# Kernel tuning notes

Measured on AMD Instinct MI355X. Metric: run time of the kernel, lower is better.

## Reference

```python
"""Two-layer interleaved hybrid streaming-encoder trunk (chunk-causal, CHUNK = 64).

Layer i uses token mixer (i mod 2): layer 0 = multi-scale retention (RetNet,
chunkwise-recurrent form), layer 1 = Mamba-2 SSD mixer (grouped B/C, causal
depthwise conv, SiLU gate, chunked scan). Every layer is followed by a dense
squared-ReLU MLP. Every sub-layer uses sandwich RMSNorm:
    h = h + RMSNorm_post(sublayer(RMSNorm_pre(h))).

Inputs : x (BATCH, SEQ, D_MODEL) float32 plus per-layer parameters (stacked on a
         leading layer axis per parameter family).
Output : (BATCH, SEQ, D_MODEL).
"""
import math
import jax, jax.numpy as jnp
from jax import lax

D_MODEL = 2048
BATCH = 2
SEQ = 8192
DEPTH = 2

CHUNK = 64
N_MIXERS = 2
N_RET_LAYERS = (DEPTH + 1) // 2
N_SSD_LAYERS = DEPTH // 2
RMS_EPS = 1e-6

RET_HEAD_DK = 256
RET_HEADS = D_MODEL // RET_HEAD_DK
RET_QK = RET_HEADS * RET_HEAD_DK
RET_HEAD_DV = 2 * RET_HEAD_DK
RET_V = RET_HEADS * RET_HEAD_DV
RET_IN = 2 * RET_QK + 2 * RET_V
ROPE_BASE = 10000.0
GN_EPS = 1e-5

SSD_EXPAND = 2
SSD_D_INNER = SSD_EXPAND * D_MODEL
SSD_HEADDIM = 64
SSD_HEADS = SSD_D_INNER // SSD_HEADDIM
SSD_GROUPS = 8
SSD_HEADS_PER_GROUP = SSD_HEADS // SSD_GROUPS
SSD_STATE = 128
SSD_CONV_W = 4
SSD_CONV_DIM = SSD_D_INNER + 2 * SSD_GROUPS * SSD_STATE
SSD_IN = SSD_D_INNER + SSD_CONV_DIM + SSD_HEADS
SSD_NORM_GROUPS = SSD_GROUPS

D_FF = 4 * D_MODEL


def rms_norm(x, w):
    xf = x.astype(jnp.float32)
    y = xf * lax.rsqrt(jnp.mean(xf * xf, axis=-1, keepdims=True) + RMS_EPS)
    return (y * w.astype(jnp.float32)).astype(x.dtype)


def to_chunks(t):
    b, s = t.shape[:2]
    return jnp.moveaxis(t.reshape(b, s // CHUNK, CHUNK, *t.shape[2:]), 1, 0)


def from_chunks(t):
    t = jnp.moveaxis(t, 0, 1)
    return t.reshape(t.shape[0], t.shape[1] * t.shape[2], *t.shape[3:])


def rotary(t, pos):
    half = t.shape[-1] // 2
    inv_freq = ROPE_BASE ** (-jnp.arange(half, dtype=jnp.float32) / half)
    ang = pos.astype(jnp.float32)[:, None] * inv_freq[None, :]
    cos = jnp.cos(ang)[None, :, None, :]
    sin = jnp.sin(ang)[None, :, None, :]
    t1, t2 = t[..., :half], t[..., half:]
    return jnp.concatenate([t1 * cos - t2 * sin, t1 * sin + t2 * cos], axis=-1)


def retention_mixer(u, w_in, gn_w, w_out):
    """Multi-scale retention, chunkwise-recurrent, chunk-causal.
    Within a chunk: decay gamma^|n-m| (whole chunk visible); across chunks the
    standard RetNet recurrence R_i = gamma^B R_{i-1} + K^T (V * zeta)."""
    b, s, _ = u.shape
    f32 = jnp.float32
    proj = u @ w_in
    q, k, v, g = jnp.split(proj, [RET_QK, 2 * RET_QK, 2 * RET_QK + RET_V], axis=-1)
    pos = jnp.arange(s)
    q = rotary(q.astype(f32).reshape(b, s, RET_HEADS, RET_HEAD_DK), pos)
    k = rotary(k.astype(f32).reshape(b, s, RET_HEADS, RET_HEAD_DK), pos) * (RET_HEAD_DK ** -0.5)
    v = v.astype(f32).reshape(b, s, RET_HEADS, RET_HEAD_DV)

    log_gamma = jnp.log1p(-jnp.exp2(-5.0 - jnp.arange(RET_HEADS, dtype=f32)))
    idx = jnp.arange(CHUNK, dtype=f32)
    dist = jnp.abs(idx[:, None] - idx[None, :])
    dmat = jnp.exp(dist[None] * log_gamma[:, None, None])
    xi = jnp.exp((idx[:, None] + 1.0) * log_gamma[None, :])
    zeta = jnp.exp((CHUNK - 1.0 - idx)[:, None] * log_gamma[None, :])
    chunk_decay = jnp.exp(CHUNK * log_gamma)

    def step(state, inp):
        qc, kc, vc = inp
        scores = jnp.einsum('blhd,bmhd->bhlm', qc, kc) * dmat[None]
        inner = jnp.einsum('bhlm,bmhv->blhv', scores, vc)
        cross = jnp.einsum('blhd,bhdv->blhv', qc, state) * xi[None, :, :, None]
        state = state * chunk_decay[None, :, None, None] + jnp.einsum(
            'bmhd,bmhv->bhdv', kc * zeta[None, :, :, None], vc)
        return state, inner + cross

    state0 = jnp.zeros((b, RET_HEADS, RET_HEAD_DK, RET_HEAD_DV), f32)
    _, o = lax.scan(step, state0, (to_chunks(q), to_chunks(k), to_chunks(v)))
    o = from_chunks(o)
    mu = jnp.mean(o, axis=-1, keepdims=True)
    var = jnp.mean(jnp.square(o - mu), axis=-1, keepdims=True)
    o = ((o - mu) * lax.rsqrt(var + GN_EPS)).reshape(b, s, RET_V) * gn_w.astype(f32)
    y = jax.nn.silu(g.astype(f32)) * o
    return y.astype(u.dtype) @ w_out


def causal_depthwise_conv(t, w, bias):
    s = t.shape[1]
    width = w.shape[0]
    tp = jnp.pad(t, ((0, 0), (width - 1, 0), (0, 0)))
    out = bias[None, None, :]
    for tap in range(width):
        out = out + tp[:, tap:tap + s, :] * w[tap][None, None, :]
    return out


def ssd_mixer(u, w_in, conv_w, conv_b, dt_bias, a_log, d_skip, norm_w, w_out):
    """Mamba-2 SSD mixer with grouped B/C, chunked scan over CHUNK-frame chunks."""
    b, s, _ = u.shape
    f32 = jnp.float32
    G, R, P, N = SSD_GROUPS, SSD_HEADS_PER_GROUP, SSD_HEADDIM, SSD_STATE
    proj = u @ w_in
    z, xbc, dt = jnp.split(proj, [SSD_D_INNER, SSD_D_INNER + SSD_CONV_DIM], axis=-1)
    xbc = jax.nn.silu(causal_depthwise_conv(xbc, conv_w, conv_b))
    xs, bm, cm = jnp.split(xbc, [SSD_D_INNER, SSD_D_INNER + G * N], axis=-1)
    xs = xs.astype(f32).reshape(b, s, G, R, P)
    bm = bm.astype(f32).reshape(b, s, G, N)
    cm = cm.astype(f32).reshape(b, s, G, N)
    dt = jax.nn.softplus(dt.astype(f32) + dt_bias.astype(f32)).reshape(b, s, G, R)
    a = -jnp.exp(a_log.astype(f32)).reshape(G, R)
    da = dt * a[None, None]
    xdt = xs * dt[..., None]
    tril = jnp.tril(jnp.ones((CHUNK, CHUNK), dtype=bool))

    def step(state, inp):
        xc, ac, bc, cc = inp
        acum = jnp.cumsum(ac, axis=1)
        seg = acum[:, :, None] - acum[:, None, :]
        lmat = jnp.exp(jnp.where(tril[None, :, :, None, None], seg, -jnp.inf))
        cb = jnp.einsum('blgn,bsgn->blsg', cc, bc)
        y_diag = jnp.einsum('blsgr,bsgrp->blgrp', cb[..., None] * lmat, xc)
        y_off = jnp.einsum('blgn,bgrpn->blgrp', cc, state) * jnp.exp(acum)[..., None]
        decay_to_end = jnp.exp(acum[:, -1:] - acum)
        state = state * jnp.exp(acum[:, -1])[..., None, None] + jnp.einsum(
            'bsgn,bsgrp->bgrpn', bc, xc * decay_to_end[..., None])
        return state, y_diag + y_off

    state0 = jnp.zeros((b, G, R, P, N), f32)
    _, ys = lax.scan(step, state0, (to_chunks(xdt), to_chunks(da), to_chunks(bm), to_chunks(cm)))
    y = from_chunks(ys) + d_skip.astype(f32).reshape(G, R)[None, None, :, :, None] * xs
    y = y.reshape(b, s, SSD_D_INNER) * jax.nn.silu(z.astype(f32))
    yg = y.reshape(b, s, SSD_NORM_GROUPS, SSD_D_INNER // SSD_NORM_GROUPS)
    yg = yg * lax.rsqrt(jnp.mean(yg * yg, axis=-1, keepdims=True) + RMS_EPS)
    y = yg.reshape(b, s, SSD_D_INNER) * norm_w.astype(f32)
    return y.astype(u.dtype) @ w_out


def sq_relu_mlp(u, w_up, w_down):
    h = jax.nn.relu(u @ w_up)
    return (h * h) @ w_down


def setup_inputs(seed: int = 0) -> dict:
    key = jax.random.key(seed)
    ks = jax.random.split(key, 20)
    f32 = jnp.float32

    def nrm(k, shape, scale):
        return jax.random.normal(k, shape, f32) * scale

    def gain(k, shape):
        return 1.0 + 0.05 * jax.random.normal(k, shape, f32)

    x = jax.random.normal(ks[0], (BATCH, SEQ, D_MODEL), f32)
    norm_mix_pre = gain(ks[1], (DEPTH, D_MODEL))
    norm_mix_post = gain(ks[2], (DEPTH, D_MODEL))
    norm_ffn_pre = gain(ks[3], (DEPTH, D_MODEL))
    norm_ffn_post = gain(ks[4], (DEPTH, D_MODEL))

    ret_w_in = nrm(ks[5], (N_RET_LAYERS, D_MODEL, RET_IN), D_MODEL ** -0.5)
    ret_gn_w = gain(ks[6], (N_RET_LAYERS, RET_V))
    ret_w_out = nrm(ks[7], (N_RET_LAYERS, RET_V, D_MODEL), RET_V ** -0.5)

    ssd_w_in = nrm(ks[8], (N_SSD_LAYERS, D_MODEL, SSD_IN), D_MODEL ** -0.5)
    ssd_conv_w = nrm(ks[9], (N_SSD_LAYERS, SSD_CONV_W, SSD_CONV_DIM), SSD_CONV_W ** -0.5)
    ssd_conv_b = nrm(ks[10], (N_SSD_LAYERS, SSD_CONV_DIM), 0.02)
    dt0 = jnp.exp(jax.random.uniform(ks[11], (N_SSD_LAYERS, SSD_HEADS), f32,
                                     math.log(1e-3), math.log(1e-1)))
    ssd_dt_bias = dt0 + jnp.log(-jnp.expm1(-dt0))
    ssd_a_log = jnp.log(jax.random.uniform(ks[12], (N_SSD_LAYERS, SSD_HEADS), f32, 1.0, 16.0))
    ssd_d = gain(ks[13], (N_SSD_LAYERS, SSD_HEADS))
    ssd_norm_w = gain(ks[14], (N_SSD_LAYERS, SSD_D_INNER))
    ssd_w_out = nrm(ks[15], (N_SSD_LAYERS, SSD_D_INNER, D_MODEL), SSD_D_INNER ** -0.5)

    mlp_w_up = nrm(ks[16], (DEPTH, D_MODEL, D_FF), D_MODEL ** -0.5)
    mlp_w_down = nrm(ks[17], (DEPTH, D_FF, D_MODEL), D_FF ** -0.5)

    return {"x": x,
            "norm_mix_pre": norm_mix_pre, "norm_mix_post": norm_mix_post,
            "norm_ffn_pre": norm_ffn_pre, "norm_ffn_post": norm_ffn_post,
            "ret_w_in": ret_w_in, "ret_gn_w": ret_gn_w, "ret_w_out": ret_w_out,
            "ssd_w_in": ssd_w_in, "ssd_conv_w": ssd_conv_w, "ssd_conv_b": ssd_conv_b,
            "ssd_dt_bias": ssd_dt_bias, "ssd_a_log": ssd_a_log, "ssd_d": ssd_d,
            "ssd_norm_w": ssd_norm_w, "ssd_w_out": ssd_w_out,
            "mlp_w_up": mlp_w_up, "mlp_w_down": mlp_w_down}


def reference(x, norm_mix_pre, norm_mix_post, norm_ffn_pre, norm_ffn_post,
              ret_w_in, ret_gn_w, ret_w_out,
              ssd_w_in, ssd_conv_w, ssd_conv_b, ssd_dt_bias, ssd_a_log, ssd_d,
              ssd_norm_w, ssd_w_out, mlp_w_up, mlp_w_down):
    h = x
    for i in range(DEPTH):
        j = i // N_MIXERS
        u = rms_norm(h, norm_mix_pre[i])
        if i % N_MIXERS == 0:
            m = retention_mixer(u, ret_w_in[j], ret_gn_w[j], ret_w_out[j])
        else:
            m = ssd_mixer(u, ssd_w_in[j], ssd_conv_w[j], ssd_conv_b[j], ssd_dt_bias[j],
                          ssd_a_log[j], ssd_d[j], ssd_norm_w[j], ssd_w_out[j])
        h = h + rms_norm(m, norm_mix_post[i])
        u = rms_norm(h, norm_ffn_pre[i])
        h = h + rms_norm(sq_relu_mlp(u, mlp_w_up[i], mlp_w_down[i]), norm_ffn_post[i])
    return h
```

## Files before the change

kernel.hip:

```cpp
#include <hip/hip_runtime.h>
#include <hip/hip_cooperative_groups.h>
#include <cstdio>
namespace cg = cooperative_groups;

#define LAS __attribute__((address_space(3)))
typedef unsigned short bf16_t;
typedef short bf16x8 __attribute__((ext_vector_type(8)));
typedef short s16x4 __attribute__((ext_vector_type(4)));
typedef float f32x4 __attribute__((ext_vector_type(4)));
typedef float f32x2 __attribute__((ext_vector_type(2)));
typedef unsigned u32x4 __attribute__((ext_vector_type(4)));
typedef unsigned u32x2 __attribute__((ext_vector_type(2)));

constexpr int T = 16384, DM = 2048, SEQ = 8192;
constexpr int RIN = 12288;
constexpr int SIN = 10304, SINP = 10496;
constexpr int DFF = 8192;
constexpr int NTHREADS = 512;
constexpr int LDS_STAGE = 131072;
constexpr int LDS_BYTES = LDS_STAGE + 16;

constexpr size_t OFF_WA = 0;
constexpr size_t OFF_WB = 50331648;
constexpr size_t OFF_ACT = OFF_WB + 33554432;
// ... 424 lines not shown
            {
                bf16_t* ob = vb + (size_t)(c * 64) * RIN + c2 * 16 + fr;
#pragma unroll
                for (int j = 0; j < 4; ++j) { const int l = lm * 16 + fq * 4 + j; ob[(size_t)l * RIN] = (bf16_t)f2bf(aI[j] + (aX0[j] + aX1[j]) * xi[j]); }
            }
#pragma unroll
            for (int a = 0; a < 2; ++a)
#pragma unroll
                for (int cc = 0; cc < 2; ++cc) accS[a][cc] *= cdecay;
#pragma unroll
            for (int ks = 0; ks < 2; ++ks) {
                const bf16x8 ad0 = tr_frag(Ks, QS, ks * 32, (wid * 2 + 0) * 16, lane);
                const bf16x8 ad1 = tr_frag(Ks, QS, ks * 32, (wid * 2 + 1) * 16, lane);
                const bf16x8 bv0 = tr_frag(Vz, VS, ks * 32, 0, lane);
                const bf16x8 bv1 = tr_frag(Vz, VS, ks * 32, 16, lane);
                accS[0][0] = __builtin_amdgcn_mfma_f32_16x16x32_bf16(ad0, bv0, accS[0][0], 0, 0, 0);
                accS[0][1] = __builtin_amdgcn_mfma_f32_16x16x32_bf16(ad0, bv1, accS[0][1], 0, 0, 0);
                accS[1][0] = __builtin_amdgcn_mfma_f32_16x16x32_bf16(ad1, bv0, accS[1][0], 0, 0, 0);
                accS[1][1] = __builtin_amdgcn_mfma_f32_16x16x32_bf16(ad1, bv1, accS[1][1], 0, 0, 0);
            }
#pragma unroll
            for (int a = 0; a < 2; ++a)
#pragma unroll
                for (int cc = 0; cc < 2; ++cc) {
                    u32x2 w; w.x = pk2(accS[a][cc][0], accS[a][cc][1]); w.y = pk2(accS[a][cc][2], accS[a][cc][3]);
                    *(LAS u32x2*)(Stn + (cc * 16 + fr) * QS + ((wid * 2 + a) * 16 + fq * 4) * 2) = w;
                }
            LDS_BARRIER();
          }
        }
#undef RET_LOAD
    }
}

__device__ __forceinline__ void ret_gn(bf16_t* proj, const float* gnw, int wg, int G) {
    const int tid_ = otid(); const int wave = tid_ >> 6, lane = tid_ & 63;
    constexpr int NP = 4;
    for (int pair0 = (wg * 8 + wave) * NP; pair0 < T * 8; pair0 += G * 8 * NP) {
        u32x4 ov[NP], gv[NP];
#pragma unroll
        for (int q = 0; q < NP; ++q) { const int pair = pair0 + q, t = pair >> 3, h = pair & 7;
            const bf16_t* op = proj + (size_t)t * RIN + 4096 + h * 512 + lane * 8; ov[q] = *(const u32x4*)op; gv[q] = *(const u32x4*)(op + 4096); }
#pragma unroll
        for (int q = 0; q < NP; ++q) { const int pair = pair0 + q, t = pair >> 3, h = pair & 7;
            bf16_t* gp = proj + (size_t)t * RIN + 8192 + h * 512 + lane * 8;
            float o[8] = {bflo(ov[q].x), bfhi(ov[q].x), bflo(ov[q].y), bfhi(ov[q].y), bflo(ov[q].z), bfhi(ov[q].z), bflo(ov[q].w), bfhi(ov[q].w)};
            float g[8] = {bflo(gv[q].x), bfhi(gv[q].x), bflo(gv[q].y), bfhi(gv[q].y), bflo(gv[q].z), bfhi(gv[q].z), bflo(gv[q].w), bfhi(gv[q].w)};
            float s = 0.f;
#pragma unroll
            for (int e = 0; e < 8; ++e) s += o[e];
            const float mu = wave_sum(s) * (1.0f / 512.0f);
            float qq = 0.f;
#pragma unroll
            for (int e = 0; e < 8; ++e) { o[e] -= mu; qq += o[e] * o[e]; }
            const float rstd = rsqrtf(wave_sum(qq) * (1.0f / 512.0f) + 1e-5f);
            const f32x4 w0 = *(const f32x4*)(gnw + h * 512 + lane * 8), w1 = *(const f32x4*)(gnw + h * 512 + lane * 8 + 4);
            float y[8];
#pragma unroll
            for (int e = 0; e < 8; ++e) y[e] = silu(g[e]) * (o[e] * rstd) * (e < 4 ? w0[e & 3] : w1[e & 3]);
            u32x4 w; w.x = pk2(y[0], y[1]); w.y = pk2(y[2], y[3]); w.z = pk2(y[4], y[5]); w.w = pk2(y[6], y[7]);
            *(u32x4*)gp = w; }
    }
}

__device__ __forceinline__ void ssd_pre(const bf16_t* proj, bf16_t* halo, float* dtv, float* acv, const float* dt_bias, const float* a_log, int wg, int G) {
    const int tid = otid();
    const int gt = wg * NTHREADS + tid, gs = G * NTHREADS;
    for (int e = gt; e < 256 * 3 * 768; e += gs) {
        const int oc = e % 768, r = (e / 768) % 3, ck = e / (768 * 3);
        const u32x4 v = *(const u32x4*)(proj + (size_t)(ck * 64 + 61 + r) * SINP + 4096 + oc * 8);
        *(u32x4*)(halo + ((size_t)ck * 3 + r) * 6144 + oc * 8) = v;
    }
    const int wave = tid >> 6, lane = tid & 63;
    for (int task = wg * 8 + wave; task < 256 * 64; task += G * 8) {
        const int ck = task >> 6, hd = task & 63;
        const float x = bf2f(proj[(size_t)(ck * 64 + lane) * SINP + 10240 + hd]) + dt_bias[hd];
        const float dt = x > 20.f ? x : log1pf(expf(x));
        float sa = dt * (-expf(a_log[hd]));
#pragma unroll
        for (int o = 1; o < 64; o <<= 1) { const float tt = __shfl_up(sa, o); if (lane >= o) sa += tt; }
        dtv[(size_t)task * 64 + lane] = dt; acv[(size_t)task * 64 + lane] = sa;
    }
}
__device__ __forceinline__ void ssd_conv(bf16_t* proj, const bf16_t* halo, const float* cw, const float* cb, int wg, int G) {
    const int gt = wg * NTHREADS + otid(), gs = G * NTHREADS;
    for (int e = gt; e < 256 * 768; e += gs) {
        const int oc = e % 768, ck = e / 768, col = oc * 8;
        float w[4][8], bias[8];
#pragma unroll
        for (int tp = 0; tp < 4; ++tp) { const f32x4 a = *(const f32x4*)(cw + tp * 6144 + col), b = *(const f32x4*)(cw + tp * 6144 + col + 4);
#pragma unroll
            for (int i = 0; i < 4; ++i) { w[tp][i] = a[i]; w[tp][4 + i] = b[i]; } }
        { const f32x4 a = *(const f32x4*)(cb + col), b = *(const f32x4*)(cb + col + 4);
#pragma unroll
            for (int i = 0; i < 4; ++i) { bias[i] = a[i]; bias[4 + i] = b[i]; } }
        float p3[8], p2[8], p1[8];
        if ((ck & 127) == 0) {
#pragma unroll
            for (int i = 0; i < 8; ++i) { p3[i] = 0.f; p2[i] = 0.f; p1[i] = 0.f; }
        } else {
            const bf16_t* hp = halo + ((size_t)(ck - 1) * 3) * 6144 + col;
            const u32x4 a = *(const u32x4*)hp, b = *(const u32x4*)(hp + 6144), c = *(const u32x4*)(hp + 2 * 6144);
            p3[0] = bflo(a.x); p3[1] = bfhi(a.x); p3[2] = bflo(a.y); p3[3] = bfhi(a.y); p3[4] = bflo(a.z); p3[5] = bfhi(a.z); p3[6] = bflo(a.w); p3[7] = bfhi(a.w);
            p2[0] = bflo(b.x); p2[1] = bfhi(b.x); p2[2] = bflo(b.y); p2[3] = bfhi(b.y); p2[4] = bflo(b.z); p2[5] = bfhi(b.z); p2[6] = bflo(b.w); p2[7] = bfhi(b.w);
            p1[0] = bflo(c.x); p1[1] = bfhi(c.x); p1[2] = bflo(c.y); p1[3] = bfhi(c.y); p1[4] = bflo(c.z); p1[5] = bfhi(c.z); p1[6] = bflo(c.w); p1[7] = bfhi(c.w);
        }
        bf16_t* rp = proj + (size_t)(ck * 64) * SINP + 4096 + col;
        for (int r8 = 0; r8 < 64; r8 += 8) {
          u32x4 xvv[8];
#pragma unroll
          for (int rr = 0; rr < 8; ++rr) xvv[rr] = *(const u32x4*)(rp + (size_t)(r8 + rr) * SINP);
#pragma unroll
          for (int rr = 0; rr < 8; ++rr) {
            const int r = r8 + rr; const u32x4 xv = xvv[rr];
            float x[8] = {bflo(xv.x), bfhi(xv.x), bflo(xv.y), bfhi(xv.y), bflo(xv.z), bfhi(xv.z), bflo(xv.w), bfhi(xv.w)};
            float y[8];
#pragma unroll
            for (int i = 0; i < 8; ++i) { const float s = bias[i] + w[0][i] * p3[i] + w[1][i] * p2[i] + w[2][i] * p1[i] + w[3][i] * x[i]; y[i] = silu(s); p3[i] = p2[i]; p2[i] = p1[i]; p1[i] = x[i]; }
            u32x4 o; o.x = pk2(y[0], y[1]); o.y = pk2(y[2], y[3]); o.z = pk2(y[4], y[5]); o.w = pk2(y[6], y[7]);
            *(u32x4*)(rp + (size_t)r * SINP) = o;
          }
        }
    }
}

__device__ __forceinline__ void ssd_cb(const bf16_t* proj, bf16_t* CBg, LAS unsigned char* lds, int wg, int G) {
    const int tid = otid(), lane = tid & 63, wid = __builtin_amdgcn_readfirstlane(tid >> 6), fr = lane & 15, fq = lane >> 4;
    constexpr int CS = 272;
    LAS unsigned char* Cs = lds; LAS unsigned char* Bs = lds + 17408;
    const int lm = wid >> 1, c2 = wid & 1;
    u32x4 rc[2], rb[2];
    int u = wg;
    if (u < 2048) {
        const bf16_t* bb = proj + (size_t)((u >> 3) * 64) * SINP + 8192 + (u & 7) * 128;
#pragma unroll
        for (int i = 0; i < 2; ++i) { const int idx = i * 512 + tid, row = idx >> 4, ch = idx & 15; rb[i] = *(const u32x4*)(bb + (size_t)row * SINP + ch * 8); rc[i] = *(const u32x4*)(bb + 1024 + (size_t)row * SINP + ch * 8); }
    }
    for (; u < 2048; u += G) {
        const int g = u & 7, t0 = (u >> 3) * 64;
#pragma unroll
        for (int i = 0; i < 2; ++i) { const int idx = i * 512 + tid, row = idx >> 4, ch = idx & 15; *(LAS u32x4*)(Cs + row * CS + ch * 16) = rc[i]; *(LAS u32x4*)(Bs + row * CS + ch * 16) = rb[i]; }
        LDS_BARRIER();
        const int un = u + G;
        if (un < 2048) {
            const bf16_t* bb = proj + (size_t)((un >> 3) * 64) * SINP + 8192 + (un & 7) * 128;
#pragma unroll
            for (int i = 0; i < 2; ++i) { const int idx = i * 512 + tid, row = idx >> 4, ch = idx & 15; rb[i] = *(const u32x4*)(bb + (size_t)row * SINP + ch * 8); rc[i] = *(const u32x4*)(bb + 1024 + (size_t)row * SINP + ch * 8); }
        }
        f32x4 aW0 = {0.f, 0.f, 0.f, 0.f}, aW1 = {0.f, 0.f, 0.f, 0.f};
#pragma unroll
        for (int ks = 0; ks < 4; ++ks) {
            const bf16x8 a = *(const LAS bf16x8*)(Cs + (lm * 16 + fr) * CS + ks * 64 + fq * 16);
            const bf16x8 b0 = *(const LAS bf16x8*)(Bs + ((c2 * 2 + 0) * 16 + fr) * CS + ks * 64 + fq * 16);
            const bf16x8 b1 = *(const LAS bf16x8*)(Bs + ((c2 * 2 + 1) * 16 + fr) * CS + ks * 64 + fq * 16);
            aW0 = __builtin_amdgcn_mfma_f32_16x16x32_bf16(a, b0, aW0, 0, 0, 0);
            aW1 = __builtin_amdgcn_mfma_f32_16x16x32_bf16(a, b1, aW1, 0, 0, 0);
        }
#pragma unroll
        for (int j = 0; j < 4; ++j) { const int l = lm * 16 + fq * 4 + j;
            bf16_t* pp = CBg + ((size_t)(t0 + l) * 8 + g) * 64 + (c2 * 2) * 16 + fr;
            pp[0] = (bf16_t)f2bf(aW0[j]); pp[16] = (bf16_t)f2bf(aW1[j]); }
        LDS_BARRIER();
    }
}

__device__ __forceinline__ void ssd_scan(bf16_t* proj, const bf16_t* CBg, const float* dtv, const float* acv, const float* d_skip, LAS unsigned char* lds, int wg, int G) {
    const int tid = otid(), lane = tid & 63, wid = __builtin_amdgcn_readfirstlane(tid >> 6), fr = lane & 15, fq = lane >> 4;
    constexpr int CS = 272, XS = 80, WS = 144;
    LAS unsigned char* Cs = lds; LAS unsigned char* Bs = lds + 17408; LAS unsigned char* Xs = lds + 34816; LAS unsigned char* Xw = lds + 39936; LAS unsigned char* Zs = lds + 45056;
    LAS unsigned char* Ws = lds + 50176; LAS unsigned char* Sts0 = lds + 59392; LAS float* acum = (LAS float*)(lds + 76800);
    const int lm = wid >> 1, c2 = wid & 1;
    for (int unit = wg; unit < 256; unit += G) {
        const int grp = unit & 7, ii = unit >> 3, b = ii >> 4, hd = grp * 8 + ((ii & 15) >> 1), ph = ii & 1;
        const float dsk = d_skip[hd];
        f32x4 accT[2];
        accT[0] = (f32x4){0.f, 0.f, 0.f, 0.f}; accT[1] = (f32x4){0.f, 0.f, 0.f, 0.f};
        for (int i = tid; i < 8704 / 4; i += NTHREADS) ((LAS unsigned*)Sts0)[i] = 0u;
        const bf16_t* base = proj + (size_t)(b * SEQ) * SINP;
        const bf16_t* bb = base + 8192 + grp * 128;
        const bf16_t* cbp = base + 9216 + grp * 128;
        bf16_t* xb = (bf16_t*)base + 4096 + hd * 64 + ph * 32;
        const bf16_t* zb = base + hd * 64 + ph * 32;
        const int xrow = (tid & 255) >> 2, xch = tid & 3;
        const int wrow = tid >> 3, ws0 = (tid & 7) * 8;
        const bf16_t* cgp = CBg + ((size_t)(b * SEQ + wrow) * 8 + grp) * 64 + ws0;
        const float* dtp = dtv + ((size_t)(b * 128) * 64 + hd) * 64;
        const float* acp = acv + ((size_t)(b * 128) * 64 + hd) * 64;
        u32x4 rc[2][2], rb[2][2], rxz[2], rcb[2]; f32x4 rds[2][2], ras[2][2]; float ral[2], rax[2], rdx[2], rat[2], ra0[2] = {0.f, 0.f};
#define SSD_PREFETCH(S_, cc_) do { const size_t ro_ = (size_t)(cc_) * 64 * SINP; \
            _Pragma("unroll") for (int i = 0; i < 2; ++i) { const int idx = i * 512 + tid, row = idx >> 4, ch = idx & 15; rc[S_][i] = *(const u32x4*)(cbp + ro_ + (size_t)row * SINP + ch * 8); rb[S_][i] = *(const u32x4*)(bb + ro_ + (size_t)row * SINP + ch * 8); } \
            rxz[S_] = *(const u32x4*)((tid < 256 ? (const bf16_t*)xb : zb) + ro_ + (size_t)xrow * SINP + xch * 8); \
            rcb[S_] = *(const u32x4*)(cgp + (size_t)(cc_) * 64 * 512); \
            const float* d_ = dtp + (size_t)(cc_) * 4096; const float* a_ = acp + (size_t)(cc_) * 4096; \
            rds[S_][0] = *(const f32x4*)(d_ + ws0); rds[S_][1] = *(const f32x4*)(d_ + ws0 + 4); ras[S_][0] = *(const f32x4*)(a_ + ws0); ras[S_][1] = *(const f32x4*)(a_ + ws0 + 4); \
            ral[S_] = a_[wrow]; rax[S_] = a_[xrow]; rdx[S_] = d_[xrow]; rat[S_] = a_[63]; if (tid < 64) ra0[S_] = a_[tid]; } while (0)
        SSD_PREFETCH(0, 0); SSD_PREFETCH(1, 1);
        for (int c0 = 0; c0 < 128; c0 += 2) {
#pragma unroll
          for (int par = 0; par < 2; ++par) {
            const int c = c0 + par;
            LAS unsigned char* Stc = Sts0 + par * 8704; LAS unsigned char* Stn = Sts0 + (par ^ 1) * 8704;
#pragma unroll
            for (int i = 0; i < 2; ++i) { const int idx = i * 512 + tid, row = idx >> 4, ch = idx & 15; *(LAS u32x4*)(Cs + row * CS + ch * 16) = rc[par][i]; *(LAS u32x4*)(Bs + row * CS + ch * 16) = rb[par][i]; }
            const u32x4 rxv = rxz[par];
            *(LAS u32x4*)((tid < 256 ? Xs : Zs) + xrow * XS + xch * 16) = rxv;
            if (tid < 256) {
                const float f = rdx[par] * expf(rat[par] - rax[par]);
                u32x4 z; z.x = pk2(bflo(rxv.x) * f, bfhi(rxv.x) * f); z.y = pk2(bflo(rxv.y) * f, bfhi(rxv.y) * f); z.z = pk2(bflo(rxv.z) * f, bfhi(rxv.z) * f); z.w = pk2(bflo(rxv.w) * f, bfhi(rxv.w) * f);
                *(LAS u32x4*)(Xw + xrow * XS + xch * 16) = z;
            }
            {
                const u32x4 rcv = rcb[par];
                const float cv[8] = {bflo(rcv.x), bfhi(rcv.x), bflo(rcv.y), bfhi(rcv.y), bflo(rcv.z), bfhi(rcv.z), bflo(rcv.w), bfhi(rcv.w)};
                float wv[8];
#pragma unroll
                for (int e = 0; e < 8; ++e) { const float as = e < 4 ? ras[par][0][e & 3] : ras[par][1][e & 3], ds = e < 4 ? rds[par][0][e & 3] : rds[par][1][e & 3];
                    wv[e] = (wrow >= ws0 + e) ? cv[e] * expf(ral[par] - as) * ds : 0.f; }
                u32x4 w; w.x = pk2(wv[0], wv[1]); w.y = pk2(wv[2], wv[3]); w.z = pk2(wv[4], wv[5]); w.w = pk2(wv[6], wv[7]);
                *(LAS u32x4*)(Ws + wrow * WS + ws0 * 2) = w;
            }
            if (tid < 64) acum[tid] = ra0[par];
            LDS_BARRIER();
            if (c + 2 < 128) SSD_PREFETCH(par, c + 2);
            const float atot = acum[63];
            float al[4];
#pragma unroll
            for (int j = 0; j < 4; ++j) al[j] = acum[lm * 16 + fq * 4 + j];
            f32x4 aY0 = {0.f, 0.f, 0.f, 0.f}, aY1 = {0.f, 0.f, 0.f, 0.f}, aD = {0.f, 0.f, 0.f, 0.f};
#pragma unroll
            for (int ks = 0; ks < 4; ks += 2) {
                const bf16x8 a0 = *(const LAS bf16x8*)(Cs + (lm * 16 + fr) * CS + ks * 64 + fq * 16);
                const bf16x8 s0 = *(const LAS bf16x8*)(Stc + (c2 * 16 + fr) * CS + ks * 64 + fq * 16);
                const bf16x8 a1 = *(const LAS bf16x8*)(Cs + (lm * 16 + fr) * CS + (ks + 1) * 64 + fq * 16);
                const bf16x8 s1 = *(const LAS bf16x8*)(Stc + (c2 * 16 + fr) * CS + (ks + 1) * 64 + fq * 16);
                aY0 = __builtin_amdgcn_mfma_f32_16x16x32_bf16(a0, s0, aY0, 0, 0, 0);
                aY1 = __builtin_amdgcn_mfma_f32_16x16x32_bf16(a1, s1, aY1, 0, 0, 0);
            }
#pragma unroll
            for (int ks = 0; ks < 2; ++ks) {
                const bf16x8 a = *(const LAS bf16x8*)(Ws + (lm * 16 + fr) * WS + ks * 64 + fq * 16);
                const bf16x8 bx = tr_frag(Xs, XS, ks * 32, c2 * 16, lane);
                aD = __builtin_amdgcn_mfma_f32_16x16x32_bf16(a, bx, aD, 0, 0, 0);
            }
            {
                const int pc = c2 * 16 + fr;
                bf16_t* ob = xb + (size_t)(c * 64) * SINP + pc;
#pragma unroll
                for (int j = 0; j < 4; ++j) { const int l = lm * 16 + fq * 4 + j;
                    const float xv = bf2f(*(const LAS bf16_t*)(Xs + l * XS + pc * 2)), zv = bf2f(*(const LAS bf16_t*)(Zs + l * XS + pc * 2));
                    const float y = aD[j] + (aY0[j] + aY1[j]) * expf(al[j]) + dsk * xv;
                    ob[(size_t)l * SINP] = (bf16_t)f2bf(y * silu(zv)); }
            }
            const float sdec = expf(atot);
            accT[0] *= sdec; accT[1] *= sdec;
#pragma unroll
            for (int ks = 0; ks < 2; ++ks) {
                const bf16x8 an_ = tr_frag(Bs, CS, ks * 32, wid * 16, lane);
                const bf16x8 bp0 = tr_frag(Xw, XS, ks * 32, 0, lane);
                const bf16x8 bp1 = tr_frag(Xw, XS, ks * 32, 16, lane);
                accT[0] = __builtin_amdgcn_mfma_f32_16x16x32_bf16(an_, bp0, accT[0], 0, 0, 0);
                accT[1] = __builtin_amdgcn_mfma_f32_16x16x32_bf16(an_, bp1, accT[1], 0, 0, 0);
            }
#pragma unroll
            for (int pi = 0; pi < 2; ++pi) {
                u32x2 w; w.x = pk2(accT[pi][0], accT[pi][1]); w.y = pk2(accT[pi][2], accT[pi][3]);
                *(LAS u32x2*)(Stn + (pi * 16 + fr) * CS + (wid * 16 + fq * 4) * 2) = w;
            }
            LDS_BARRIER();
          }
        }
#undef SSD_PREFETCH
    }
}

__device__ __forceinline__ void ssd_norm(bf16_t* proj, const float* nw, int wg, int G) {
    const int tid_ = otid(); const int wave = tid_ >> 6, lane = tid_ & 63;
    constexpr int NP = 4;
    for (int pair0 = (wg * 8 + wave) * NP; pair0 < T * 8; pair0 += G * 8 * NP) {
        u32x4 yv[NP];
#pragma unroll
        for (int q = 0; q < NP; ++q) { const int pair = pair0 + q, t = pair >> 3, gr = pair & 7; yv[q] = *(const u32x4*)(proj + (size_t)t * SINP + 4096 + gr * 512 + lane * 8); }
#pragma unroll
        for (int q = 0; q < NP; ++q) { const int pair = pair0 + q, t = pair >> 3, gr = pair & 7;
            bf16_t* yp = proj + (size_t)t * SINP + 4096 + gr * 512 + lane * 8;
            float y[8] = {bflo(yv[q].x), bfhi(yv[q].x), bflo(yv[q].y), bfhi(yv[q].y), bflo(yv[q].z), bfhi(yv[q].z), bflo(yv[q].w), bfhi(yv[q].w)};
            float qq = 0.f;
#pragma unroll
            for (int e = 0; e < 8; ++e) qq += y[e] * y[e];
            const float r = rsqrtf(wave_sum(qq) * (1.0f / 512.0f) + 1e-6f);
            const f32x4 w0 = *(const f32x4*)(nw + gr * 512 + lane * 8), w1 = *(const f32x4*)(nw + gr * 512 + lane * 8 + 4);
            u32x4 w; w.x = pk2(y[0] * r * w0[0], y[1] * r * w0[1]); w.y = pk2(y[2] * r * w0[2], y[3] * r * w0[3]);
            w.z = pk2(y[4] * r * w1[0], y[5] * r * w1[1]); w.w = pk2(y[6] * r * w1[2], y[7] * r * w1[3]);
            *(u32x4*)yp = w; }
    }
}

#define XB_TMO      128
#define XB_XCNT(j)  (256  + 64 * (j))
#define XB_XSUB(j)  (1280 + 64 * (j))
#define XB_XGEN(j)  (2304 + 64 * (j))
#define XB_TOP      3328
#define XB_TOPGEN   3392
#define XCD_BAR_WORDS 3456
#define XB_SPIN_CAP (1u << 18)
__device__ __forceinline__ unsigned xb_ld(unsigned* p)              { return __hip_atomic_load(p, __ATOMIC_RELAXED, __HIP_MEMORY_SCOPE_AGENT); }
__device__ __forceinline__ unsigned xb_add(unsigned* p, unsigned v) { return __hip_atomic_fetch_add(p, v, __ATOMIC_RELAXED, __HIP_MEMORY_SCOPE_AGENT); }
// ... 16 lines not shown
        if (sum == G) break;
        __builtin_amdgcn_s_sleep(1);
        if ((++sp & 255u) == 0u) { if (xb_ld(&bar[XB_TMO])) break; if (sp > XB_SPIN_CAP) { atomicAdd(&bar[XB_TMO], 1u); break; } }
    }
    nloc = mine > 0u ? mine : 1u; nx = cnt > 0u ? cnt : 1u;
}
__device__ __forceinline__ void xcd_barrier(const XcdBarrier& b) {
    asm volatile("s_waitcnt vmcnt(0)" ::: "memory");
    __syncthreads();
    if (threadIdx.x == 0) {
        unsigned* bar = b.bar;
        __builtin_amdgcn_s_waitcnt(0);
        unsigned nloc = b.st[0], nx = b.st[1];
        if (nloc == 0u) { xcd_barrier_complete(bar, b.x, nloc, nx); b.st[0] = nloc; b.st[1] = nx; }
        const unsigned old = xb_add(&bar[XB_XSUB(b.x)], 1u);
        const unsigned gen = old / nloc;
        if (old + 1u == (gen + 1u) * nloc) {
            __builtin_amdgcn_fence(__ATOMIC_RELEASE, "agent");
            asm volatile("s_waitcnt vmcnt(0)" ::: "memory");
            const unsigned og = xb_add(&bar[XB_TOP], 1u);
            const unsigned tg = og / nx;
            if (og + 1u == (tg + 1u) * nx) xb_add(&bar[XB_TOPGEN], 1u);
            else XB_SPIN(xb_ld(&bar[XB_TOPGEN]) == tg, bar);
            __builtin_amdgcn_fence(__ATOMIC_ACQUIRE, "agent");
            xb_add(&bar[XB_XGEN(b.x)], 1u);
            asm volatile("s_waitcnt vmcnt(0)" ::: "memory");
        } else {
            XB_SPIN(xb_ld(&bar[XB_XGEN(b.x)]) == gen, bar);
            __builtin_amdgcn_fence(__ATOMIC_ACQUIRE, "agent");
            asm volatile("s_waitcnt vmcnt(0)" ::: "memory");
        }
    }
    __syncthreads();
}

struct Params {
    const float* x; const float* nmp; const float* nmq; const float* nfp; const float* nfq;
    const float* ret_w_in; const float* ret_gn_w; const float* ret_w_out;
    const float* ssd_w_in; const float* conv_w; const float* conv_b; const float* dt_bias; const float* a_log; const float* d_skip; const float* ssd_norm_w; const float* ssd_w_out;
    const float* w_up; const float* w_down;
    float* out; unsigned char* ws;
};


__global__ void __launch_bounds__(NTHREADS, 2) mega(Params p) {
    extern __shared__ __attribute__((aligned(16))) unsigned char lds_raw[];
    LAS unsigned char* lds = (LAS unsigned char*)lds_raw;
    cg::grid_group grid = cg::this_grid();
    const int G = gridDim.x, wg = blockIdx.x;
    bf16_t* WA = (bf16_t*)(p.ws + OFF_WA); bf16_t* WB = (bf16_t*)(p.ws + OFF_WB);
    bf16_t* ACT = (bf16_t*)(p.ws + OFF_ACT); bf16_t* U_ACT = (bf16_t*)(p.ws + OFF_ACT + HID_BYTES); bf16_t* F_ACT = (bf16_t*)(p.ws + OFF_ACT + HID_BYTES);
    bf16_t* U_R2 = (bf16_t*)(p.ws + OFF_R2); bf16_t* MF_R2 = (bf16_t*)(p.ws + OFF_R2);
    float* ROT = (float*)(p.ws + OFF_ROT); bf16_t* HALO = (bf16_t*)(p.ws + OFF_HALO); float* DTV = (float*)(p.ws + OFF_DTV); float* ACV = (float*)(p.ws + OFF_ACV); bf16_t* CBG = (bf16_t*)(p.ws + OFF_CBG); bf16_t* PG = (bf16_t*)p.out; bf16_t* HB1 = (bf16_t*)p.out; bf16_t* HB2 = (bf16_t*)(p.ws + OFF_ACT + HID_BYTES + 67108864);

#define GEMM(KIND, ...) do { const pg8::Gemm gd = pg8::Gemm{__VA_ARGS__}; pg8::StaticOrder S; S.init(gd.M, gd.N, G, wg); pg8::gemm_phase<KIND>(lds, gd, S); GSYNC(); } while (0)
    unsigned* barw = (unsigned*)(p.ws + OFF_BAR);
    volatile LAS unsigned* bst = (volatile LAS unsigned*)(lds + LDS_STAGE);
    if (wg == 0) for (int i = threadIdx.x; i < XCD_BAR_WORDS; i += NTHREADS) barw[i] = 0u;
    if (threadIdx.x < 2) bst[threadIdx.x] = 0u;
    norm_pass(NormDesc{0, p.x, nullptr, nullptr, nullptr, p.nmp, U_R2, 0, 0}, wg, G);
    convert_w(ConvDesc{p.ret_w_in, WA, 2048, RIN, RIN, 1}, lds, wg, G);
    convert_w(ConvDesc{p.ret_w_out, WB, 4096, 2048, 2048, 0}, lds, wg, G);
    rot_table(ROT, wg, G);
    grid.sync();
    const XcdBarrier xb = xcd_barrier_post(barw, bst);
#define GSYNC() xcd_barrier(xb)
    GEMM(3, U_R2, WA, T, RIN, 2048, 2048, 3, ACT, RIN, ROT);
    ret_pre(ACT, PG, lds, wg, G); GSYNC();
    ret_scan(ACT, PG, lds, wg, G); GSYNC();
    ret_gn(ACT, p.ret_gn_w, wg, G); GSYNC();
    GEMM(1, ACT + 8192, WB, T, 2048, 4096, RIN, 1, MF_R2, 2048, nullptr);
    norm_pass(NormDesc{1, MF_R2, p.x, HB1, p.nmq, p.nfp, U_ACT, 0, 1}, wg, G);
    convert_w(ConvDesc{p.w_up, WA, 2048, DFF, DFF, 0}, lds, wg, G);
    convert_w(ConvDesc{p.w_down, WB, DFF, 2048, 2048, 0}, lds, wg, G);
    GSYNC();
    GEMM(2, U_ACT, WA, T, DFF, 2048, 2048, 2, ACT, DFF, nullptr);
    GEMM(1, ACT, WB, T, 2048, DFF, DFF, 1, F_ACT, 2048, nullptr);
    norm_pass(NormDesc{1, F_ACT, HB1, HB1, p.nfq, p.nmp + DM, U_R2, 1, 1}, wg, G);
    convert_w(ConvDesc{p.ssd_w_in, WA, 2048, SIN, SINP, 0}, lds, wg, G);
    convert_w(ConvDesc{p.ssd_w_out, WB, 4096, 2048, 2048, 0}, lds, wg, G);
    GSYNC();
    GEMM(1, U_R2, WA, T, SINP, 2048, 2048, 1, ACT, SINP, nullptr);
    ssd_pre(ACT, HALO, DTV, ACV, p.dt_bias, p.a_log, wg, G); GSYNC();
    ssd_conv(ACT, HALO, p.conv_w, p.conv_b, wg, G); GSYNC();
    ssd_cb(ACT, CBG, lds, wg, G); GSYNC();
    ssd_scan(ACT, CBG, DTV, ACV, p.d_skip, lds, wg, G); GSYNC();
    ssd_norm(ACT, p.ssd_norm_w, wg, G); GSYNC();
    GEMM(1, ACT + 4096, WB, T, 2048, 4096, SINP, 1, MF_R2, 2048, nullptr);
    norm_pass(NormDesc{1, MF_R2, HB1, HB2, p.nmq + DM, p.nfp + DM, U_ACT, 1, 1}, wg, G);
    convert_w(ConvDesc{p.w_up + (size_t)2048 * DFF, WA, 2048, DFF, DFF, 0}, lds, wg, G);
    convert_w(ConvDesc{p.w_down + (size_t)DFF * 2048, WB, DFF, 2048, 2048, 0}, lds, wg, G);
    GSYNC();
    GEMM(2, U_ACT, WA, T, DFF, 2048, 2048, 2, ACT, DFF, nullptr);
    GEMM(1, ACT, WB, T, 2048, DFF, DFF, 1, F_ACT, 2048, nullptr);
    norm_pass(NormDesc{2, F_ACT, HB2, p.out, p.nfq + DM, nullptr, nullptr, 1, 0}, wg, G);
#undef GEMM
#undef GSYNC
}

extern "C" void kernel_launch(void* const* d_in, const int* in_sizes, int n_in, void* d_out, int out_size, void* d_ws, size_t ws_size, hipStream_t stream) {
    static int grid_blocks = 0;
    if (!grid_blocks) {
        int dev = 0, cus = 0, per_cu = 0;
        hipGetDevice(&dev);
        hipDeviceGetAttribute(&cus, hipDeviceAttributeMultiprocessorCount, dev);
        hipFuncSetAttribute((const void*)mega, hipFuncAttributeMaxDynamicSharedMemorySize, LDS_BYTES);
        hipOccupancyMaxActiveBlocksPerMultiprocessor(&per_cu, (const void*)mega, NTHREADS, LDS_BYTES);
        if (per_cu < 1) per_cu = 1;
        grid_blocks = cus * per_cu;
        if (ws_size < WS_END) { fprintf(stderr, "kernel_launch: workspace too small: %zu < %zu\n", ws_size, (size_t)WS_END); grid_blocks = -1; }
    }
    if (grid_blocks < 0) return;
    Params p{};
    p.x = (const float*)d_in[0]; p.nmp = (const float*)d_in[1]; p.nmq = (const float*)d_in[2]; p.nfp = (const float*)d_in[3]; p.nfq = (const float*)d_in[4];
    p.ret_w_in = (const float*)d_in[5]; p.ret_gn_w = (const float*)d_in[6]; p.ret_w_out = (const float*)d_in[7];
    p.ssd_w_in = (const float*)d_in[8]; p.conv_w = (const float*)d_in[9]; p.conv_b = (const float*)d_in[10]; p.dt_bias = (const float*)d_in[11];
    p.a_log = (const float*)d_in[12]; p.d_skip = (const float*)d_in[13]; p.ssd_norm_w = (const float*)d_in[14]; p.ssd_w_out = (const float*)d_in[15];
    p.w_up = (const float*)d_in[16]; p.w_down = (const float*)d_in[17];
    p.out = (float*)d_out; p.ws = (unsigned char*)d_ws;
    void* args[] = {&p};
    hipError_t e = hipLaunchCooperativeKernel((const void*)mega, dim3(grid_blocks), dim3(NTHREADS), args, LDS_BYTES, stream);
    if (e != hipSuccess) fprintf(stderr, "cooperative launch failed: %s (grid %d)\n", hipGetErrorString(e), grid_blocks);
}
```

Measured before the change: 5.048 ms.

## Fuse SSD causal depthwise conv into CB and scan phases

Removes the standalone ssd_conv pass and its grid barrier. The B/C conv+SiLU is now computed inside ssd_cb from raw projections plus halo rows, written to LDS for the CB matmul and back to global for the scan. The x conv is recomputed inside ssd_scan from prefetched neighbour rows. The scan prefetch pipeline is reduced from two stages to one, likely to make room in registers for the extra halo prefetch. The intent is to save a full read/write pass over the conv channels and one sync, at the cost of extra per-chunk compute, register pressure and less prefetch depth.

```diff
diff --git a/kernel.hip b/kernel.hip
--- a/kernel.hip
+++ b/kernel.hip
@@ -530,71 +530,55 @@
         dtv[(size_t)task * 64 + lane] = dt; acv[(size_t)task * 64 + lane] = sa;
     }
 }
-__device__ __forceinline__ void ssd_conv(bf16_t* proj, const bf16_t* halo, const float* cw, const float* cb, int wg, int G) {
-    const int gt = wg * NTHREADS + otid(), gs = G * NTHREADS;
-    for (int e = gt; e < 256 * 768; e += gs) {
-        const int oc = e % 768, ck = e / 768, col = oc * 8;
-        float w[4][8], bias[8];
-#pragma unroll
-        for (int tp = 0; tp < 4; ++tp) { const f32x4 a = *(const f32x4*)(cw + tp * 6144 + col), b = *(const f32x4*)(cw + tp * 6144 + col + 4);
-#pragma unroll
-            for (int i = 0; i < 4; ++i) { w[tp][i] = a[i]; w[tp][4 + i] = b[i]; } }
-        { const f32x4 a = *(const f32x4*)(cb + col), b = *(const f32x4*)(cb + col + 4);
-#pragma unroll
-            for (int i = 0; i < 4; ++i) { bias[i] = a[i]; bias[4 + i] = b[i]; } }
-        float p3[8], p2[8], p1[8];
-        if ((ck & 127) == 0) {
-#pragma unroll
-            for (int i = 0; i < 8; ++i) { p3[i] = 0.f; p2[i] = 0.f; p1[i] = 0.f; }
-        } else {
-            const bf16_t* hp = halo + ((size_t)(ck - 1) * 3) * 6144 + col;
-            const u32x4 a = *(const u32x4*)hp, b = *(const u32x4*)(hp + 6144), c = *(const u32x4*)(hp + 2 * 6144);
-            p3[0] = bflo(a.x); p3[1] = bfhi(a.x); p3[2] = bflo(a.y); p3[3] = bfhi(a.y); p3[4] = bflo(a.z); p3[5] = bfhi(a.z); p3[6] = bflo(a.w); p3[7] = bfhi(a.w);
-            p2[0] = bflo(b.x); p2[1] = bfhi(b.x); p2[2] = bflo(b.y); p2[3] = bfhi(b.y); p2[4] = bflo(b.z); p2[5] = bfhi(b.z); p2[6] = bflo(b.w); p2[7] = bfhi(b.w);
-            p1[0] = bflo(c.x); p1[1] = bfhi(c.x); p1[2] = bflo(c.y); p1[3] = bfhi(c.y); p1[4] = bflo(c.z); p1[5] = bfhi(c.z); p1[6] = bflo(c.w); p1[7] = bfhi(c.w);
-        }
-        bf16_t* rp = proj + (size_t)(ck * 64) * SINP + 4096 + col;
-        for (int r8 = 0; r8 < 64; r8 += 8) {
-          u32x4 xvv[8];
-#pragma unroll
-          for (int rr = 0; rr < 8; ++rr) xvv[rr] = *(const u32x4*)(rp + (size_t)(r8 + rr) * SINP);
-#pragma unroll
-          for (int rr = 0; rr < 8; ++rr) {
-            const int r = r8 + rr; const u32x4 xv = xvv[rr];
-            float x[8] = {bflo(xv.x), bfhi(xv.x), bflo(xv.y), bfhi(xv.y), bflo(xv.z), bfhi(xv.z), bflo(xv.w), bfhi(xv.w)};
-            float y[8];
-#pragma unroll
-            for (int i = 0; i < 8; ++i) { const float s = bias[i] + w[0][i] * p3[i] + w[1][i] * p2[i] + w[2][i] * p1[i] + w[3][i] * x[i]; y[i] = silu(s); p3[i] = p2[i]; p2[i] = p1[i]; p1[i] = x[i]; }
-            u32x4 o; o.x = pk2(y[0], y[1]); o.y = pk2(y[2], y[3]); o.z = pk2(y[4], y[5]); o.w = pk2(y[6], y[7]);
-            *(u32x4*)(rp + (size_t)r * SINP) = o;
-          }
-        }
-    }
-}
-
-__device__ __forceinline__ void ssd_cb(const bf16_t* proj, bf16_t* CBg, LAS unsigned char* lds, int wg, int G) {
+__device__ __forceinline__ void ssd_cb(bf16_t* proj, const bf16_t* halo, const float* cw, const float* cbias, bf16_t* CBg, LAS unsigned char* lds, int wg, int G) {
     const int tid = otid(), lane = tid & 63, wid = __builtin_amdgcn_readfirstlane(tid >> 6), fr = lane & 15, fq = lane >> 4;
     constexpr int CS = 272;
-    LAS unsigned char* Cs = lds; LAS unsigned char* Bs = lds + 17408;
+    LAS unsigned char* Cs = lds; LAS unsigned char* Bs = lds + 17408; LAS unsigned char* RB = lds + 34816; LAS unsigned char* RC = lds + 53248;
+    LAS float* Wl = (LAS float*)(lds + 71680);
     const int lm = wid >> 1, c2 = wid & 1;
-    u32x4 rc[2], rb[2];
+    u32x4 rc[2], rb[2], rh; f32x4 rw;
+    const int hm = tid / 48, hr = (tid % 48) >> 4, hch = tid & 15;
+#define CB_LOAD(u_) do { const int g_ = (u_) & 7, bc_ = (u_) >> 3; const bf16_t* bb_ = proj + (size_t)(bc_ * 64) * SINP + 8192 + g_ * 128; \
+        _Pragma("unroll") for (int i = 0; i < 2; ++i) { const int idx = i * 512 + tid, row = idx >> 4, ch = idx & 15; rb[i] = *(const u32x4*)(bb_ + (size_t)row * SINP + ch * 8); rc[i] = *(const u32x4*)(bb_ + 1024 + (size_t)row * SINP + ch * 8); } \
+        rh = (u32x4){0u, 0u, 0u, 0u}; \
+        if (tid < 96 && (bc_ & 127) != 0) rh = *(const u32x4*)(halo + ((size_t)(bc_ - 1) * 3 + hr) * 6144 + 4096 + hm * 1024 + g_ * 128 + hch * 8); \
+        if (tid < 320) { const int m_ = tid / 160, q_ = tid % 160, tp_ = q_ >> 5, c4_ = q_ & 31; const int col_ = 4096 + m_ * 1024 + g_ * 128 + c4_ * 4; \
+            rw = tp_ < 4 ? *(const f32x4*)(cw + tp_ * 6144 + col_) : *(const f32x4*)(cbias + col_); } } while (0)
     int u = wg;
-    if (u < 2048) {
-        const bf16_t* bb = proj + (size_t)((u >> 3) * 64) * SINP + 8192 + (u & 7) * 128;
-#pragma unroll
-        for (int i = 0; i < 2; ++i) { const int idx = i * 512 + tid, row = idx >> 4, ch = idx & 15; rb[i] = *(const u32x4*)(bb + (size_t)row * SINP + ch * 8); rc[i] = *(const u32x4*)(bb + 1024 + (size_t)row * SINP + ch * 8); }
-    }
+    if (u < 2048) CB_LOAD(u);
     for (; u < 2048; u += G) {
         const int g = u & 7, t0 = (u >> 3) * 64;
 #pragma unroll
-        for (int i = 0; i < 2; ++i) { const int idx = i * 512 + tid, row = idx >> 4, ch = idx & 15; *(LAS u32x4*)(Cs + row * CS + ch * 16) = rc[i]; *(LAS u32x4*)(Bs + row * CS + ch * 16) = rb[i]; }
+        for (int i = 0; i < 2; ++i) { const int idx = i * 512 + tid, row = idx >> 4, ch = idx & 15; *(LAS u32x4*)(RC + (row + 3) * CS + ch * 16) = rc[i]; *(LAS u32x4*)(RB + (row + 3) * CS + ch * 16) = rb[i]; }
+        if (tid < 96) *(LAS u32x4*)((hm ? RC : RB) + hr * CS + hch * 16) = rh;
+        if (tid < 320) { const int m_ = tid / 160, q_ = tid % 160; *(LAS f32x4*)(Wl + m_ * 640 + (q_ >> 5) * 128 + (q_ & 31) * 4) = rw; }
         LDS_BARRIER();
         const int un = u + G;
-        if (un < 2048) {
-            const bf16_t* bb = proj + (size_t)((un >> 3) * 64) * SINP + 8192 + (un & 7) * 128;
-#pragma unroll
-            for (int i = 0; i < 2; ++i) { const int idx = i * 512 + tid, row = idx >> 4, ch = idx & 15; rb[i] = *(const u32x4*)(bb + (size_t)row * SINP + ch * 8); rc[i] = *(const u32x4*)(bb + 1024 + (size_t)row * SINP + ch * 8); }
-        }
+        if (un < 2048) CB_LOAD(un);
+#pragma unroll
+        for (int mtx = 0; mtx < 2; ++mtx) {
+            LAS unsigned char* R = mtx ? RC : RB; LAS unsigned char* O = mtx ? Cs : Bs;
+            const LAS float* wl = Wl + mtx * 640;
+#pragma unroll
+            for (int i = 0; i < 2; ++i) {
+                const int idx = i * 512 + tid, row = idx >> 4, ch = idx & 15;
+                float acc8[8];
+                { const f32x4 b0 = *(const LAS f32x4*)(wl + 512 + ch * 8), b1 = *(const LAS f32x4*)(wl + 512 + ch * 8 + 4);
+#pragma unroll
+                  for (int e = 0; e < 4; ++e) { acc8[e] = b0[e]; acc8[4 + e] = b1[e]; } }
+#pragma unroll
+                for (int tp = 0; tp < 4; ++tp) {
+                    const u32x4 xv = *(const LAS u32x4*)(R + (row + tp) * CS + ch * 16);
+                    const f32x4 w0 = *(const LAS f32x4*)(wl + tp * 128 + ch * 8), w1 = *(const LAS f32x4*)(wl + tp * 128 + ch * 8 + 4);
+                    acc8[0] += w0[0] * bflo(xv.x); acc8[1] += w0[1] * bfhi(xv.x); acc8[2] += w0[2] * bflo(xv.y); acc8[3] += w0[3] * bfhi(xv.y);
+                    acc8[4] += w1[0] * bflo(xv.z); acc8[5] += w1[1] * bfhi(xv.z); acc8[6] += w1[2] * bflo(xv.w); acc8[7] += w1[3] * bfhi(xv.w);
+                }
+                u32x4 o; o.x = pk2(silu(acc8[0]), silu(acc8[1])); o.y = pk2(silu(acc8[2]), silu(acc8[3])); o.z = pk2(silu(acc8[4]), silu(acc8[5])); o.w = pk2(silu(acc8[6]), silu(acc8[7]));
+                *(LAS u32x4*)(O + row * CS + ch * 16) = o;
+                *(u32x4*)(proj + (size_t)(t0 + row) * SINP + 8192 + mtx * 1024 + g * 128 + ch * 8) = o;
+            }
+        }
+        LDS_BARRIER();
         f32x4 aW0 = {0.f, 0.f, 0.f, 0.f}, aW1 = {0.f, 0.f, 0.f, 0.f};
 #pragma unroll
         for (int ks = 0; ks < 4; ++ks) {
@@ -610,13 +594,15 @@
             pp[0] = (bf16_t)f2bf(aW0[j]); pp[16] = (bf16_t)f2bf(aW1[j]); }
         LDS_BARRIER();
     }
-}
-
-__device__ __forceinline__ void ssd_scan(bf16_t* proj, const bf16_t* CBg, const float* dtv, const float* acv, const float* d_skip, LAS unsigned char* lds, int wg, int G) {
+#undef CB_LOAD
+}
+
+__device__ __forceinline__ void ssd_scan(bf16_t* proj, const bf16_t* halo, const float* cw, const float* cbias, const bf16_t* CBg, const float* dtv, const float* acv, const float* d_skip, LAS unsigned char* lds, int wg, int G) {
     const int tid = otid(), lane = tid & 63, wid = __builtin_amdgcn_readfirstlane(tid >> 6), fr = lane & 15, fq = lane >> 4;
     constexpr int CS = 272, XS = 80, WS = 144;
     LAS unsigned char* Cs = lds; LAS unsigned char* Bs = lds + 17408; LAS unsigned char* Xs = lds + 34816; LAS unsigned char* Xw = lds + 39936; LAS unsigned char* Zs = lds + 45056;
     LAS unsigned char* Ws = lds + 50176; LAS unsigned char* Sts0 = lds + 59392; LAS float* acum = (LAS float*)(lds + 76800);
+    LAS float* Wx = (LAS float*)(lds + 77056);
     const int lm = wid >> 1, c2 = wid & 1;
     for (int unit = wg; unit < 256; unit += G) {
         const int grp = unit & 7, ii = unit >> 3, b = ii >> 4, hd = grp * 8 + ((ii & 15) >> 1), ph = ii & 1;
@@ -631,45 +617,64 @@
         const bf16_t* zb = base + hd * 64 + ph * 32;
         const int xrow = (tid & 255) >> 2, xch = tid & 3;
         const int wrow = tid >> 3, ws0 = (tid & 7) * 8;
+        if (tid < 40) { const int tp = tid >> 3, c4 = tid & 7; const int col = hd * 64 + ph * 32 + c4 * 4; *(LAS f32x4*)(Wx + tp * 32 + c4 * 4) = tp < 4 ? *(const f32x4*)(cw + tp * 6144 + col) : *(const f32x4*)(cbias + col); }
+        const bf16_t* hxb = halo + (size_t)(b * 128) * 3 * 6144 + hd * 64 + ph * 32 + xch * 8;
         const bf16_t* cgp = CBg + ((size_t)(b * SEQ + wrow) * 8 + grp) * 64 + ws0;
         const float* dtp = dtv + ((size_t)(b * 128) * 64 + hd) * 64;
         const float* acp = acv + ((size_t)(b * 128) * 64 + hd) * 64;
-        u32x4 rc[2][2], rb[2][2], rxz[2], rcb[2]; f32x4 rds[2][2], ras[2][2]; float ral[2], rax[2], rdx[2], rat[2], ra0[2] = {0.f, 0.f};
+        u32x4 rc[2][2], rb[2][2], rxz[2], rcb[2], rxh[2][3]; f32x4 rds[2][2], ras[2][2]; float ral[2], rax[2], rdx[2], rat[2], ra0[2] = {0.f, 0.f};
 #define SSD_PREFETCH(S_, cc_) do { const size_t ro_ = (size_t)(cc_) * 64 * SINP; \
             _Pragma("unroll") for (int i = 0; i < 2; ++i) { const int idx = i * 512 + tid, row = idx >> 4, ch = idx & 15; rc[S_][i] = *(const u32x4*)(cbp + ro_ + (size_t)row * SINP + ch * 8); rb[S_][i] = *(const u32x4*)(bb + ro_ + (size_t)row * SINP + ch * 8); } \
             rxz[S_] = *(const u32x4*)((tid < 256 ? (const bf16_t*)xb : zb) + ro_ + (size_t)xrow * SINP + xch * 8); \
+            if (tid < 256) { _Pragma("unroll") for (int k_ = 1; k_ <= 3; ++k_) { const int r_ = xrow - k_; \
+                rxh[S_][k_ - 1] = r_ >= 0 ? *(const u32x4*)(xb + ro_ + (size_t)r_ * SINP + xch * 8) : ((cc_) > 0 ? *(const u32x4*)(hxb + ((size_t)((cc_) - 1) * 3 + (3 + r_)) * 6144) : (u32x4){0u, 0u, 0u, 0u}); } } \
             rcb[S_] = *(const u32x4*)(cgp + (size_t)(cc_) * 64 * 512); \
             const float* d_ = dtp + (size_t)(cc_) * 4096; const float* a_ = acp + (size_t)(cc_) * 4096; \
             rds[S_][0] = *(const f32x4*)(d_ + ws0); rds[S_][1] = *(const f32x4*)(d_ + ws0 + 4); ras[S_][0] = *(const f32x4*)(a_ + ws0); ras[S_][1] = *(const f32x4*)(a_ + ws0 + 4); \
             ral[S_] = a_[wrow]; rax[S_] = a_[xrow]; rdx[S_] = d_[xrow]; rat[S_] = a_[63]; if (tid < 64) ra0[S_] = a_[tid]; } while (0)
-        SSD_PREFETCH(0, 0); SSD_PREFETCH(1, 1);
+        LDS_BARRIER();
+        SSD_PREFETCH(0, 0);
         for (int c0 = 0; c0 < 128; c0 += 2) {
 #pragma unroll
           for (int par = 0; par < 2; ++par) {
             const int c = c0 + par;
             LAS unsigned char* Stc = Sts0 + par * 8704; LAS unsigned char* Stn = Sts0 + (par ^ 1) * 8704;
 #pragma unroll
-            for (int i = 0; i < 2; ++i) { const int idx = i * 512 + tid, row = idx >> 4, ch = idx & 15; *(LAS u32x4*)(Cs + row * CS + ch * 16) = rc[par][i]; *(LAS u32x4*)(Bs + row * CS + ch * 16) = rb[par][i]; }
-            const u32x4 rxv = rxz[par];
-            *(LAS u32x4*)((tid < 256 ? Xs : Zs) + xrow * XS + xch * 16) = rxv;
-            if (tid < 256) {
-                const float f = rdx[par] * expf(rat[par] - rax[par]);
-                u32x4 z; z.x = pk2(bflo(rxv.x) * f, bfhi(rxv.x) * f); z.y = pk2(bflo(rxv.y) * f, bfhi(rxv.y) * f); z.z = pk2(bflo(rxv.z) * f, bfhi(rxv.z) * f); z.w = pk2(bflo(rxv.w) * f, bfhi(rxv.w) * f);
+            for (int i = 0; i < 2; ++i) { const int idx = i * 512 + tid, row = idx >> 4, ch = idx & 15; *(LAS u32x4*)(Cs + row * CS + ch * 16) = rc[0][i]; *(LAS u32x4*)(Bs + row * CS + ch * 16) = rb[0][i]; }
+            if (tid >= 256) *(LAS u32x4*)(Zs + xrow * XS + xch * 16) = rxz[0];
+            else {
+                float xc[8];
+                { const f32x4 b0 = *(const LAS f32x4*)(Wx + 128 + xch * 8), b1 = *(const LAS f32x4*)(Wx + 128 + xch * 8 + 4);
+#pragma unroll
+                  for (int e = 0; e < 4; ++e) { xc[e] = b0[e]; xc[4 + e] = b1[e]; } }
+#pragma unroll
+                for (int tp = 0; tp < 4; ++tp) {
+                    const u32x4 xv = tp == 3 ? rxz[0] : rxh[0][2 - tp];
+                    const f32x4 w0 = *(const LAS f32x4*)(Wx + tp * 32 + xch * 8), w1 = *(const LAS f32x4*)(Wx + tp * 32 + xch * 8 + 4);
+                    xc[0] += w0[0] * bflo(xv.x); xc[1] += w0[1] * bfhi(xv.x); xc[2] += w0[2] * bflo(xv.y); xc[3] += w0[3] * bfhi(xv.y);
+                    xc[4] += w1[0] * bflo(xv.z); xc[5] += w1[1] * bfhi(xv.z); xc[6] += w1[2] * bflo(xv.w); xc[7] += w1[3] * bfhi(xv.w);
+                }
+#pragma unroll
+                for (int e = 0; e < 8; ++e) xc[e] = silu(xc[e]);
+                u32x4 xo; xo.x = pk2(xc[0], xc[1]); xo.y = pk2(xc[2], xc[3]); xo.z = pk2(xc[4], xc[5]); xo.w = pk2(xc[6], xc[7]);
+                *(LAS u32x4*)(Xs + xrow * XS + xch * 16) = xo;
+                const float f = rdx[0] * expf(rat[0] - rax[0]);
+                u32x4 z; z.x = pk2(bflo(xo.x) * f, bfhi(xo.x) * f); z.y = pk2(bflo(xo.y) * f, bfhi(xo.y) * f); z.z = pk2(bflo(xo.z) * f, bfhi(xo.z) * f); z.w = pk2(bflo(xo.w) * f, bfhi(xo.w) * f);
                 *(LAS u32x4*)(Xw + xrow * XS + xch * 16) = z;
             }
             {
-                const u32x4 rcv = rcb[par];
+                const u32x4 rcv = rcb[0];
                 const float cv[8] = {bflo(rcv.x), bfhi(rcv.x), bflo(rcv.y), bfhi(rcv.y), bflo(rcv.z), bfhi(rcv.z), bflo(rcv.w), bfhi(rcv.w)};
                 float wv[8];
 #pragma unroll
-                for (int e = 0; e < 8; ++e) { const float as = e < 4 ? ras[par][0][e & 3] : ras[par][1][e & 3], ds = e < 4 ? rds[par][0][e & 3] : rds[par][1][e & 3];
-                    wv[e] = (wrow >= ws0 + e) ? cv[e] * expf(ral[par] - as) * ds : 0.f; }
+                for (int e = 0; e < 8; ++e) { const float as = e < 4 ? ras[0][0][e & 3] : ras[0][1][e & 3], ds = e < 4 ? rds[0][0][e & 3] : rds[0][1][e & 3];
+                    wv[e] = (wrow >= ws0 + e) ? cv[e] * expf(ral[0] - as) * ds : 0.f; }
                 u32x4 w; w.x = pk2(wv[0], wv[1]); w.y = pk2(wv[2], wv[3]); w.z = pk2(wv[4], wv[5]); w.w = pk2(wv[6], wv[7]);
                 *(LAS u32x4*)(Ws + wrow * WS + ws0 * 2) = w;
             }
-            if (tid < 64) acum[tid] = ra0[par];
+            if (tid < 64) acum[tid] = ra0[0];
             LDS_BARRIER();
-            if (c + 2 < 128) SSD_PREFETCH(par, c + 2);
+            if (c + 1 < 128) SSD_PREFETCH(0, c + 1);
             const float atot = acum[63];
             float al[4];
 #pragma unroll
@@ -852,9 +857,8 @@
     GSYNC();
     GEMM(1, U_R2, WA, T, SINP, 2048, 2048, 1, ACT, SINP, nullptr);
     ssd_pre(ACT, HALO, DTV, ACV, p.dt_bias, p.a_log, wg, G); GSYNC();
-    ssd_conv(ACT, HALO, p.conv_w, p.conv_b, wg, G); GSYNC();
-    ssd_cb(ACT, CBG, lds, wg, G); GSYNC();
-    ssd_scan(ACT, CBG, DTV, ACV, p.d_skip, lds, wg, G); GSYNC();
+    ssd_cb(ACT, HALO, p.conv_w, p.conv_b, CBG, lds, wg, G); GSYNC();
+    ssd_scan(ACT, HALO, p.conv_w, p.conv_b, CBG, DTV, ACV, p.d_skip, lds, wg, G); GSYNC();
     ssd_norm(ACT, p.ssd_norm_w, wg, G); GSYNC();
     GEMM(1, ACT + 4096, WB, T, 2048, 4096, SINP, 1, MF_R2, 2048, nullptr);
     norm_pass(NormDesc{1, MF_R2, HB1, HB2, p.nmq + DM, p.nfp + DM, U_ACT, 1, 1}, wg, G);
```

New measurement: 5.001 ms. About the same (-0.9%).
